# Kernel optimization log

Hardware: AMD Instinct MI355X
Metric: run time of the kernel (lower is better)

## Reference

```python
import jax
import jax.numpy as jnp
from jax import lax
import numpy as np


D_MODEL = 2048
BATCH = 1
SEQ = 16384
DEPTH = 1

CHUNK = 64
Q_BLOCK = 128
ROPE_THETA = 10000.0
EPS = 1e-6
MIX_WIDTH = D_MODEL
HEAD_DIM = 128
A_WIDTH = MIX_WIDTH // 2
B_WIDTH = MIX_WIDTH - A_WIDTH
A_HEADS = A_WIDTH // HEAD_DIM
B_HEADS = B_WIDTH // HEAD_DIM
IDX_HEADS = 16
IDX_DIM = 64
TOPK_MAX = 256
SPLITS = (A_WIDTH, A_WIDTH, A_WIDTH, A_WIDTH, IDX_HEADS * IDX_DIM, IDX_DIM, IDX_HEADS,
          B_WIDTH, B_WIDTH, B_WIDTH, B_WIDTH)
N_IN = sum(SPLITS)


def rms_norm(t, g):
    tf = t.astype(jnp.float32)
    y = tf * lax.rsqrt(jnp.mean(tf * tf, axis=-1, keepdims=True) + EPS)
    return (y * g.astype(jnp.float32)).astype(t.dtype)


def rope(t, pos):
    half = t.shape[-1] // 2
    inv_freq = ROPE_THETA ** (-jnp.arange(half, dtype=jnp.float32) / half)
    ang = pos.astype(jnp.float32)[:, :, None, None] * inv_freq
    cos, sin = jnp.cos(ang), jnp.sin(ang)
    tf = t.astype(jnp.float32)
    t1, t2 = tf[..., :half], tf[..., half:]
    return jnp.concatenate([t1 * cos - t2 * sin, t2 * cos + t1 * sin], axis=-1).astype(t.dtype)


def dsa_sparse_attention(q, k, v, q_idx, k_idx, w_idx):
    bsz, seq, n_heads, head_dim = q.shape
    n_sel = min(TOPK_MAX, seq // 4)
    key_pos = jnp.arange(seq)
    idx_scale = IDX_DIM ** -0.5
    att_scale = head_dim ** -0.5
    k_idx32 = k_idx.astype(jnp.float32)

    def one_block(blk):
        start = blk * Q_BLOCK
        qb = lax.dynamic_slice_in_dim(q, start, Q_BLOCK, axis=1)
        qib = lax.dynamic_slice_in_dim(q_idx, start, Q_BLOCK, axis=1).astype(jnp.float32)
        wb = lax.dynamic_slice_in_dim(w_idx, start, Q_BLOCK, axis=1).astype(jnp.float32)
        q_pos = start + jnp.arange(Q_BLOCK)
        limit = (q_pos // CHUNK + 1) * CHUNK
        admissible = key_pos[None, :] < limit[:, None]
        logits = jnp.einsum('bqhd,bsd->bqhs', qib, k_idx32) * idx_scale
        score = jnp.einsum('bqhs,bqh->bqs', jax.nn.relu(logits), wb)
        score = jnp.where(admissible[None], score, -jnp.inf)
        _, sel = lax.top_k(score, n_sel)
        sel_ok = sel < limit[None, :, None]
        kg = jax.vmap(lambda kk, ii: kk[ii])(k, sel)
        vg = jax.vmap(lambda vv, ii: vv[ii])(v, sel)
        s = jnp.einsum('bqhd,bqnhd->bqhn', qb, kg).astype(jnp.float32) * att_scale
        s = jnp.where(sel_ok[:, :, None, :], s, -jnp.inf)
        p = jax.nn.softmax(s, axis=-1)
        return jnp.einsum('bqhn,bqnhd->bqhd', p.astype(v.dtype), vg)

    out = lax.map(one_block, jnp.arange(seq // Q_BLOCK))
    return jnp.moveaxis(out, 0, 1).reshape(bsz, seq, n_heads, head_dim)


def hgrn2_recurrence(q, f_pre, i_in, lower_bound):
    bsz, seq, n_heads, d = q.shape
    n_chunks = seq // CHUNK

    def to_chunks(t):
        return t.astype(jnp.float32).reshape(bsz, n_chunks, CHUNK, n_heads, d).transpose(0, 3, 1, 2, 4)

    lb = lower_bound.astype(jnp.float32)[None, :, None, None, :]
    qc = jax.nn.silu(to_chunks(q))
    forget = lb + (1.0 - lb) * jax.nn.sigmoid(to_chunks(f_pre))
    kc = 1.0 - forget
    vc = to_chunks(i_in)
    b = jnp.cumsum(jnp.log(forget), axis=3)
    b_mid = b[:, :, :, CHUNK // 2 - 1:CHUNK // 2, :]
    b_last = b[:, :, :, -1:, :]
    causal = jnp.tril(jnp.ones((CHUNK, CHUNK), dtype=bool))
    a = jnp.einsum('bhncd,bhnsd->bhncs', qc * jnp.exp(b - b_mid), kc * jnp.exp(b_mid - b))
    a = jnp.where(causal, a, 0.0)
    o_intra = jnp.einsum('bhncs,bhnse->bhnce', a, vc)
    chunk_state = jnp.einsum('bhnsd,bhnse->bhnde', kc * jnp.exp(b_last - b), vc)
    chunk_decay = jnp.exp(b_last[:, :, :, 0, :])

    def step(state, inp):
        ds, dec = inp
        return state * dec[..., None] + ds, state

    _, prev = lax.scan(step, jnp.zeros((bsz, n_heads, d, d), jnp.float32),
                       (jnp.moveaxis(chunk_state, 2, 0), jnp.moveaxis(chunk_decay, 2, 0)))
    prev = jnp.moveaxis(prev, 0, 2)
    o_inter = jnp.einsum('bhncd,bhnde->bhnce', qc * jnp.exp(b), prev)
    o = (o_intra + o_inter).transpose(0, 2, 3, 1, 4).reshape(bsz, seq, n_heads, d)
    return o.astype(q.dtype)


def setup_inputs(seed: int = 0) -> dict:
    key = jax.random.key(seed)
    ks = jax.random.split(key, 14)
    x = jax.random.normal(ks[0], (BATCH, SEQ, D_MODEL), jnp.float32)
    c = jax.random.normal(ks[1], (BATCH, D_MODEL), jnp.float32)
    offset = jax.random.randint(ks[2], (BATCH, 1), 0, 4096, dtype=jnp.int32)
    positions = (offset + jnp.arange(SEQ, dtype=jnp.int32)[None, :]).astype(jnp.int32)
    ada_w = jax.random.normal(ks[3], (DEPTH, D_MODEL, 3 * D_MODEL), jnp.float32) * (0.5 * D_MODEL ** -0.5)
    ada_b = 0.02 * jax.random.normal(ks[4], (DEPTH, 3 * D_MODEL), jnp.float32)
    norm_g = 1.0 + 0.02 * jax.random.normal(ks[5], (DEPTH, D_MODEL), jnp.float32)
    w_in = jax.random.normal(ks[6], (DEPTH, D_MODEL, N_IN), jnp.float32) * D_MODEL ** -0.5
    q_norm_g = 1.0 + 0.02 * jax.random.normal(ks[7], (DEPTH, HEAD_DIM), jnp.float32)
    k_norm_g = 1.0 + 0.02 * jax.random.normal(ks[8], (DEPTH, HEAD_DIM), jnp.float32)
    idx_k_norm_g = 1.0 + 0.02 * jax.random.normal(ks[9], (DEPTH, IDX_DIM), jnp.float32)
    hgrn_lb_logits = 0.1 * jax.random.normal(ks[10], (DEPTH + 1, B_WIDTH), jnp.float32)
    hgrn_norm_g = 1.0 + 0.02 * jax.random.normal(ks[11], (DEPTH, HEAD_DIM), jnp.float32)
    w_out = jax.random.normal(ks[12], (DEPTH, MIX_WIDTH, D_MODEL), jnp.float32) * MIX_WIDTH ** -0.5
    return {'x': x, 'c': c, 'positions': positions, 'ada_w': ada_w, 'ada_b': ada_b,
            'norm_g': norm_g, 'w_in': w_in, 'q_norm_g': q_norm_g, 'k_norm_g': k_norm_g,
            'idx_k_norm_g': idx_k_norm_g, 'hgrn_lb_logits': hgrn_lb_logits,
            'hgrn_norm_g': hgrn_norm_g, 'w_out': w_out}


def reference(x, c, positions, ada_w, ada_b, norm_g, w_in, q_norm_g, k_norm_g, idx_k_norm_g,
              hgrn_lb_logits, hgrn_norm_g, w_out):
    bsz, seq, _ = x.shape
    lower_bounds = jnp.cumsum(jax.nn.softmax(hgrn_lb_logits.astype(jnp.float32), axis=0), axis=0)
    offsets = np.cumsum(SPLITS)[:-1].tolist()
    for layer in range(DEPTH):
        mod = jax.nn.silu(c) @ ada_w[layer] + ada_b[layer]
        shift, scale, gate = jnp.split(mod, 3, axis=-1)
        h = rms_norm(x, norm_g[layer]) * (1.0 + scale[:, None, :]) + shift[:, None, :]
        proj = h @ w_in[layer]
        a_q, a_k, a_v, a_g, i_q, i_k, i_w, r_q, r_f, r_i, r_g = jnp.split(proj, offsets, axis=-1)

        q = rope(rms_norm(a_q.reshape(bsz, seq, A_HEADS, HEAD_DIM), q_norm_g[layer]), positions)
        k = rope(rms_norm(a_k.reshape(bsz, seq, A_HEADS, HEAD_DIM), k_norm_g[layer]), positions)
        v = a_v.reshape(bsz, seq, A_HEADS, HEAD_DIM)
        qi = rope(i_q.reshape(bsz, seq, IDX_HEADS, IDX_DIM), positions)
        ki = rope(rms_norm(i_k, idx_k_norm_g[layer])[:, :, None, :], positions)[:, :, 0, :]
        wi = i_w * (IDX_HEADS ** -0.5)
        o_a = dsa_sparse_attention(q, k, v, qi, ki, wi).reshape(bsz, seq, A_WIDTH) * jax.nn.silu(a_g)

        lb = lower_bounds[layer].reshape(B_HEADS, HEAD_DIM)
        o_r = hgrn2_recurrence(r_q.reshape(bsz, seq, B_HEADS, HEAD_DIM),
                               r_f.reshape(bsz, seq, B_HEADS, HEAD_DIM),
                               r_i.reshape(bsz, seq, B_HEADS, HEAD_DIM), lb)
        o_r = rms_norm(o_r, hgrn_norm_g[layer]).reshape(bsz, seq, B_WIDTH) * jax.nn.silu(r_g)

        mix = jnp.concatenate([o_a, o_r], axis=-1) @ w_out[layer]
        x = x + gate[:, None, :] * mix
    return x
```

## Files before the change

kernel.hip:

```cpp
#include <hip/hip_runtime.h>
#include <hip/hip_cooperative_groups.h>
#include <cstdio>
#include <cstdint>
#include <cmath>
#include <cstring>
namespace cg = cooperative_groups;
namespace pg8 {
#define PG8_LAS __attribute__((address_space(3)))
typedef unsigned short bf16_t;
typedef short bf16x8 __attribute__((ext_vector_type(8)));
typedef float f32x4 __attribute__((ext_vector_type(4)));
typedef unsigned u32x4 __attribute__((ext_vector_type(4)));
constexpr int BM = 256, BK = 64, HALF = 128, HTB = HALF * BK * 2  , STAGE_BYTES = 8 * HTB, NXCD = 8, WGM = 8;

__host__ __device__ __forceinline__ int lds_byte(int r, int c) { const int st = (r >> 4) * 2 + (c >> 5), rr = r & 15, cc = c & 31, ob = rr * 64 + cc * 2; return st * 1024 + (ob ^ (((ob >> 9) & 1) << 5)); }
__host__ __device__ __forceinline__ void stage_rc(int b, int& R, int& C) { const int st = b / 1024, sb = b % 1024, swz = sb ^ (((sb >> 9) & 1) << 5); R = (st >> 1) * 16 + swz / 64; C = (st & 1) * 32 + (swz % 64) / 2; }
__host__ __device__ __forceinline__ int perm32(int rho) { const int n = rho >> 4, i = rho & 15; return 8 * (i >> 2) + 4 * n + (i & 3); }

struct Unit { int pm, pn; };
struct Gemm { const bf16_t* A; const bf16_t* Bt; int M, N, K; };

struct StaticOrder {
    int nM, nN, nwg, G, c;
    __host__ __device__ void init(int M, int N, int G_, int c_) { nM = M / BM; nN = N / BM; nwg = nM * nN; G = G_; c = c_; }
// ... 135 lines not shown
        if (wr == 1) PG8_BAR;
        PG8_WAIT_V(2); PG8_BAR;
        PG8_STAGE(PG8_SB(1, 0), cB + kstep, voffB); PG8_STAGE(PG8_SA(1, 0), cA + kstep, voffA); PG8_STAGE(PG8_SB(1, 1), cB + hstep + kstep, voffB);
        PG8_WAIT_V(6); PG8_BAR;
    } else {
        PG8_STAGE(PG8_SB(0, 0), cB, voffB); PG8_STAGE(PG8_SA(0, 0), cA, voffA); PG8_STAGE(PG8_SB(0, 1), cB + hstep, voffB); PG8_STAGE(PG8_SA(0, 1), cA + hstep, voffA);
        if (wr == 1) PG8_BAR;
        PG8_WAIT_V(4); PG8_BAR;
        PG8_STAGE(PG8_SB(1, 0), cB + kstep, voffB); PG8_STAGE(PG8_SA(1, 0), cA + kstep, voffA); PG8_STAGE(PG8_SB(1, 1), cB + hstep + kstep, voffB);
        PG8_WAIT_V(6); PG8_BAR;
    }
    for (;;) {
        const bool has_next = S.next(ui + 1, nxt);
        const char* nA = has_next ? (const char*)g.A + (size_t)nxt.pm * tstep : cA; const char* nB = has_next ? (const char*)g.Bt + (size_t)nxt.pn * tstep : cB;
        for (int t = 0; t < nt; t += 2) {
            const bool last = (t == nt - 2);
            const char* a1 = cA + (size_t)(t + 1) * kstep;
            const char* a2 = last ? nA : cA + (size_t)(t + 2) * kstep; const char* b2 = last ? nB : cB + (size_t)(t + 2) * kstep;
            const char* a3 = a2 + kstep; const char* b3 = b2 + kstep;
            if (last && has_next) S.a_ready(nxt);
            if constexpr (SP2) {
            PG8_LDB(B0, 0, 0); PG8_LDB(B1, 0, 1); PG8_SCHED; PG8_LDA(At, 0, 0); PG8_STAGE(PG8_SA(1, 1), a1 + hstep, voffA);
            PG8_WAIT_V(8); PG8_WAIT_L(0); PG8_BAR; PG8_MMA(0, 0, At, B0); PG8_MMA(0, 1, At, B1); PG8_BAR; PG8_SCHED;
            PG8_LDA(At, 0, 1); PG8_STAGE(PG8_SB(0, 0), b2, voffB); PG8_STAGE(PG8_SB(0, 1), b2 + hstep, voffB); PG8_STAGE(PG8_SA(0, 0), a2, voffA);
            PG8_WAIT_V(8); PG8_WAIT_L(0); PG8_BAR; PG8_MMA(1, 0, At, B0); PG8_MMA(1, 1, At, B1); PG8_BAR; PG8_SCHED;
            PG8_LDB(B0, 1, 0); PG8_LDB(B1, 1, 1); PG8_SCHED; PG8_LDA(At, 1, 0); PG8_STAGE(PG8_SA(0, 1), a2 + hstep, voffA);
            PG8_WAIT_V(8); PG8_WAIT_L(0); PG8_BAR; PG8_MMA(0, 0, At, B0); PG8_MMA(0, 1, At, B1); PG8_BAR; PG8_SCHED;
            PG8_LDA(At, 1, 1); PG8_STAGE(PG8_SB(1, 0), b3, voffB); PG8_STAGE(PG8_SB(1, 1), b3 + hstep, voffB); PG8_STAGE(PG8_SA(1, 0), a3, voffA);
            PG8_WAIT_V(8); PG8_WAIT_L(0); PG8_BAR; PG8_MMA(1, 0, At, B0); PG8_MMA(1, 1, At, B1); PG8_BAR; PG8_SCHED;
            } else {
            PG8_LDB(B0, 0, 0); PG8_SCHED; PG8_LDA(At, 0, 0); PG8_STAGE(PG8_SA(1, 1), a1 + hstep, voffA);
            PG8_WAIT_L(8); PG8_BAR; PG8_WAIT_L(0); PG8_MMA(0, 0, At, B0); PG8_BAR; PG8_SCHED;
            PG8_LDB(B1, 0, 1); PG8_STAGE(PG8_SB(0, 0), b2, voffB);
            PG8_BAR; PG8_WAIT_L(0); PG8_MMA(0, 1, At, B1); PG8_BAR;
            PG8_LDA(At, 0, 1); PG8_STAGE(PG8_SA(0, 0), a2, voffA);
            PG8_BAR; PG8_WAIT_L(0); PG8_MMA(1, 0, At, B0); PG8_BAR; PG8_SCHED;
            PG8_STAGE(PG8_SB(0, 1), b2 + hstep, voffB);
            PG8_WAIT_V(6); PG8_BAR; PG8_MMA(1, 1, At, B1); PG8_BAR;
            PG8_LDB(B0, 1, 0); PG8_SCHED; PG8_LDA(At, 1, 0); PG8_STAGE(PG8_SA(0, 1), a2 + hstep, voffA);
            PG8_WAIT_L(8); PG8_BAR; PG8_WAIT_L(0); PG8_MMA(0, 0, At, B0); PG8_BAR; PG8_SCHED;
            PG8_LDB(B1, 1, 1); PG8_STAGE(PG8_SB(1, 0), b3, voffB);
            PG8_BAR; PG8_WAIT_L(0); PG8_MMA(0, 1, At, B1); PG8_BAR;
            PG8_LDA(At, 1, 1); PG8_STAGE(PG8_SA(1, 0), a3, voffA);
            PG8_BAR; PG8_WAIT_L(0); PG8_MMA(1, 0, At, B0); PG8_BAR; PG8_SCHED;
            PG8_STAGE(PG8_SB(1, 1), b3 + hstep, voffB);
            PG8_WAIT_V(6); PG8_BAR; PG8_MMA(1, 1, At, B1); PG8_BAR;
            }
        }
        if constexpr (ALIGN_EPI) { if (wr == 0) PG8_BAR; }
        if constexpr (!Epi::AFTER_DRAIN) { E(acc, cur, wr, wc, fr, fq); S.done(cur); }
        if (!has_next) break;
#pragma unroll
        for (int a = 0; a < 2; ++a)
#pragma unroll
            for (int b = 0; b < 2; ++b)
#pragma unroll
                for (int m = 0; m < 4; ++m)
#pragma unroll
                    for (int n = 0; n < 2; ++n) acc[a][b][m][n] = (f32x4){0.f, 0.f, 0.f, 0.f};
        cur = nxt; cA = nA; cB = nB; ++ui;
        if constexpr (ALIGN_EPI) { if (wr == 1) PG8_BAR; }
    }
    PG8_WAIT_V(0);
    if constexpr (!ALIGN_EPI) { if (wr == 0) PG8_BAR; }
    PG8_BAR;
    if constexpr (Epi::AFTER_DRAIN) { E.fused(acc, cur, wr, wc, fr, fq, lds, wid, lane); S.done(cur); }
#undef PG8_SA
#undef PG8_SB
#undef PG8_STAGE
#undef PG8_LDA
#undef PG8_LDB
#undef PG8_MMA
#undef PG8_WAIT_V
#undef PG8_WAIT_L
#undef PG8_BAR
#undef PG8_SCHED
}
}

constexpr int NWAVES = 8, NTHR = NWAVES * 64;
constexpr int SEQ = 16384, DM = 2048, HD = 128, AH = 8, BH = 8, IH = 16, ID = 64, NIN = 9296;
constexpr int NPROJ = 5376;
constexpr int NWROWS = NPROJ;
#ifndef FP8_HG
#define FP8_HG 2
#endif
constexpr int N8 = 4096 + (FP8_HG ? 1024 : 0);
constexpr float EPS = 1e-6f;
#ifndef MK_N_LAUNCHES
#define MK_N_LAUNCHES 1
#endif
constexpr int N_PHASES = 7;
#ifndef IXP_SCORE
#define IXP_SCORE 1
#endif
#ifndef IXP_TAIL
#define IXP_TAIL 1
#endif
#ifndef IXP_ATOM2
#define IXP_ATOM2 0
#endif
#ifndef REP_GEMM
#define REP_GEMM 1
#endif
#ifndef REP_IDX
#define REP_IDX 1
#endif
#ifndef REP_ATT
#define REP_ATT 1
#endif
#ifndef REP_HG
#define REP_HG 1
#endif
#ifndef REP_P0
#define REP_P0 1
#endif
#ifndef REP_OUT
#define REP_OUT 1
#endif
#ifndef REP_P01
#define REP_P01 1
#endif

constexpr size_t MiB = 1u << 20;
constexpr size_t WS_CTL = 0, CTL_ZERO_BYTES = 64 * 1024;
constexpr size_t WS_WIN = 1 * MiB;
constexpr size_t WS_WOUT = 39 * MiB;
constexpr size_t WS_H = 47 * MiB;
constexpr size_t WS_PROJ = 111 * MiB;
constexpr size_t PROJ_STRIDE = 32 * MiB;
constexpr size_t WS_TAIL = 367 * MiB;
constexpr size_t WS_VT = 375 * MiB;
constexpr size_t WS_MASK = 407 * MiB;
constexpr size_t WS_IKB = 439 * MiB;
constexpr size_t WS_GS = 441 * MiB;
constexpr size_t WS_GD = 457 * MiB;
constexpr size_t WS_KF = 391 * MiB;
constexpr size_t WS_H8 = 458 * MiB;
constexpr size_t WS_STAT = 490 * MiB;
constexpr size_t WS_W8 = 491 * MiB;
constexpr size_t WS_END = 503 * MiB;
enum { PB_Q = 0, PB_K = 1, PB_AG = 2, PB_QI = 3, PB_RQ = 4, PB_RF = 5, PB_RI = 6, PB_RG = 7 };

constexpr int LDS_BYTES = 157696;
constexpr int LDS_BARST = LDS_BYTES - 64;
constexpr size_t CTL_BAR_OFF = 32768;

#define LAS __attribute__((address_space(3)))
typedef unsigned short bf16;
typedef unsigned v4u __attribute__((ext_vector_type(4)));
typedef unsigned v2u __attribute__((ext_vector_type(2)));
typedef float f32x4 __attribute__((ext_vector_type(4)));
typedef float f32x16 __attribute__((ext_vector_type(16)));
typedef short bf16x8 __attribute__((ext_vector_type(8)));

__device__ __forceinline__ unsigned f2bf(float f) { unsigned u = __builtin_bit_cast(unsigned, f); return (u + 0x7fffu + ((u >> 16) & 1u)) >> 16; }
typedef float f32x2_t __attribute__((ext_vector_type(2))); typedef __bf16 bf16x2_t __attribute__((ext_vector_type(2)));
__device__ __forceinline__ unsigned pk2(float lo, float hi) { f32x2_t v = {lo, hi}; bf16x2_t b = __builtin_convertvector(v, bf16x2_t); return __builtin_bit_cast(unsigned, b); }
__device__ __forceinline__ float bflo(unsigned w) { return __builtin_bit_cast(float, w << 16); }
__device__ __forceinline__ float bfhi(unsigned w) { return __builtin_bit_cast(float, w & 0xffff0000u); }
__device__ __forceinline__ float wave_sum(float v) {
#pragma unroll
    for (int o = 1; o < 64; o <<= 1) v += __shfl_xor(v, o);
    return v;
}
__device__ __forceinline__ float relu1(float x) { const int xi = __builtin_bit_cast(int, x); return __builtin_bit_cast(float, xi > 0 ? xi : 0); }
__device__ __forceinline__ float sigmoidf_(float x) { return __builtin_amdgcn_rcpf(1.0f + __expf(-x)); }
__device__ __forceinline__ float siluf_(float x) { return x * __builtin_amdgcn_rcpf(1.0f + __expf(-x)); }
__device__ __forceinline__ void unpack8(const v4u w, float (&f)[8]) {
    f[0] = bflo(w.x); f[1] = bfhi(w.x); f[2] = bflo(w.y); f[3] = bfhi(w.y); f[4] = bflo(w.z); f[5] = bfhi(w.z); f[6] = bflo(w.w); f[7] = bfhi(w.w);
}
__device__ __forceinline__ v4u pack8(const float (&f)[8]) { v4u w; w.x = pk2(f[0], f[1]); w.y = pk2(f[2], f[3]); w.z = pk2(f[4], f[5]); w.w = pk2(f[6], f[7]); return w; }

struct Args {
    const float* x; const float* c; const int* pos; const float* ada_w; const float* ada_b; const float* norm_g; const float* w_in;
    const float* q_norm_g; const float* k_norm_g; const float* ik_norm_g; const float* lb_logits; const float* hgrn_norm_g; const float* w_out;
    float* out; unsigned char* ws;
    float invf_a[64]; float invf_i[32];
    int ph_lo, ph_hi, bar_region, pad0;
};

__device__ __forceinline__ void transpose_item(const float* W, int N, int K, int ocol0, int nvalid, bf16* WT, int drow0, LAS float* scr, int k0, int lane) {
#pragma unroll 8
    for (int i = 0; i < 32; ++i) { const int kk = 2 * i + (lane >> 5), cc = lane & 31;
        scr[kk * 33 + cc] = (cc < nvalid) ? W[(size_t)(k0 + kk) * N + ocol0 + cc] : 0.f; }
    asm volatile("s_waitcnt lgkmcnt(0)" ::: "memory");
    const int c = lane & 7;
#pragma unroll
    for (int j = 0; j < 4; ++j) { const int n = (lane >> 3) + 8 * j; const LAS float* s = scr + (8 * c) * 33 + n;
        v4u o; o.x = pk2(s[0 * 33], s[1 * 33]); o.y = pk2(s[2 * 33], s[3 * 33]); o.z = pk2(s[4 * 33], s[5 * 33]); o.w = pk2(s[6 * 33], s[7 * 33]);
        *(v4u*)(WT + (size_t)(drow0 + n) * K + k0 + 8 * c) = o; }
    asm volatile("s_waitcnt lgkmcnt(0)" ::: "memory");
}
__device__ __forceinline__ void phase0(const Args& a, LAS unsigned char* lds, int tid, int wave, int lane, bool do_gemv) {
    bf16* WIN = (bf16*)(a.ws + WS_WIN); bf16* WOUT = (bf16*)(a.ws + WS_WOUT);
    LAS float* scr = (LAS float*)(lds + wave * 8704);
    const int gw = blockIdx.x * NWAVES + wave, NGW = gridDim.x * NWAVES;
    constexpr int I_IN = (NWROWS / 32) * (DM / 64), I_OUT = (DM / 32) * (DM / 64), I_8 = (N8 / 32) * (DM / 64);
    unsigned char* W8 = (unsigned char*)(a.ws + WS_W8);
    auto decode = [&](int it, const float*& src, int& N, int& nv, int& kind, int& drow0, int& k0) {
        if (it < I_IN) { const int nb = it % (NWROWS / 32), kb = it / (NWROWS / 32); const int d0 = nb * 32; int o; nv = 32;
            if (d0 < 1024) o = 4096 + d0; else if (d0 < 5120) o = 5200 + (d0 - 1024);
            else { const int rel = d0 - 5120; o = 5120 + rel; nv = 80 - rel; nv = nv < 0 ? 0 : (nv > 32 ? 32 : nv); if (nv == 0) o = 0; }
            kind = 0; N = NIN; drow0 = d0; k0 = kb * 64; src = a.w_in + (size_t)k0 * NIN + o;
        } else if (it < I_IN + I_OUT) { const int r = it - I_IN; const int nb = r % (DM / 32), kb = r / (DM / 32);
            kind = 1; N = DM; nv = 32; drow0 = nb * 32; k0 = kb * 64; src = a.w_out + (size_t)k0 * DM + nb * 32;
        } else { const int r = it - I_IN - I_OUT; const int nb = r % (N8 / 32), kb = r / (N8 / 32);
            kind = 2; N = NIN; nv = 32; drow0 = nb * 32; k0 = kb * 64; src = a.w_in + (size_t)k0 * NIN + (nb < 128 ? nb * 32 : 5200 + 1024 * (FP8_HG - 1) + (nb - 128) * 32); }
    };
    const int ITOT = I_IN + I_OUT + I_8;
    float cur[32], nxv[32];
    const float* csrc = nullptr; int cN = 0, cnv = 0, ckind = 0, cdrow = 0, ck0 = 0;
    if (gw < ITOT) { decode(gw, csrc, cN, cnv, ckind, cdrow, ck0);
#pragma unroll
        for (int i = 0; i < 32; ++i) cur[i] = ((lane & 31) < cnv) ? csrc[(size_t)(2 * i + (lane >> 5)) * cN + (lane & 31)] : 0.f; }
    for (int it = gw; it < ITOT; it += NGW) {
        const float* nsrc = nullptr; int nN = 0, nnv = 0, nkind = 0, ndrow = 0, nk0 = 0;
        if (it + NGW < ITOT) { decode(it + NGW, nsrc, nN, nnv, nkind, ndrow, nk0);
#pragma unroll
            for (int i = 0; i < 32; ++i) nxv[i] = ((lane & 31) < nnv) ? nsrc[(size_t)(2 * i + (lane >> 5)) * nN + (lane & 31)] : 0.f; }
#pragma unroll
        for (int i = 0; i < 32; ++i) scr[(2 * i + (lane >> 5)) * 33 + (lane & 31)] = cur[i];
        asm volatile("s_waitcnt lgkmcnt(0)" ::: "memory");
        if (ckind < 2) { bf16* WT = ckind ? WOUT : WIN; const int c = lane & 7;
#pragma unroll
            for (int j = 0; j < 4; ++j) { const int n = (lane >> 3) + 8 * j; const LAS float* sq = scr + (8 * c) * 33 + n;
                v4u o; o.x = pk2(sq[0 * 33], sq[1 * 33]); o.y = pk2(sq[2 * 33], sq[3 * 33]); o.z = pk2(sq[4 * 33], sq[5 * 33]); o.w = pk2(sq[6 * 33], sq[7 * 33]);
                *(v4u*)(WT + (size_t)(cdrow + n) * DM + ck0 + 8 * c) = o; }
        } else { const int n = lane >> 1, hf = lane & 1; const LAS float* sp = scr + (32 * hf) * 33 + n; v4u w0, w1; int t_;
#define W8PK(D, I) t_ = __builtin_amdgcn_cvt_pk_fp8_f32(sp[(I) * 33] * 32.f, sp[((I) + 1) * 33] * 32.f, 0, false); t_ = __builtin_amdgcn_cvt_pk_fp8_f32(sp[((I) + 2) * 33] * 32.f, sp[((I) + 3) * 33] * 32.f, t_, true); D = (unsigned)t_
            W8PK(w0.x, 0); W8PK(w0.y, 4); W8PK(w0.z, 8); W8PK(w0.w, 12); W8PK(w1.x, 16); W8PK(w1.y, 20); W8PK(w1.z, 24); W8PK(w1.w, 28);
#undef W8PK
            unsigned char* dst = W8 + (size_t)(cdrow + n) * DM + ck0 + 32 * hf;
            *(v4u*)dst = w0; *(v4u*)(dst + 16) = w1; }
        asm volatile("s_waitcnt lgkmcnt(0)" ::: "memory");
#pragma unroll
        for (int i = 0; i < 32; ++i) cur[i] = nxv[i];
        csrc = nsrc; cN = nN; cnv = nnv; ckind = nkind; cdrow = ndrow; ck0 = nk0;
    }
    float* mod = (float*)(a.ws + WS_CTL);
    if (do_gemv) for (int kb = blockIdx.x; kb < DM / 8; kb += gridDim.x) {
        f32x4 acc[3];
#pragma unroll
        for (int j = 0; j < 3; ++j) acc[j] = (f32x4){0.f, 0.f, 0.f, 0.f};
#pragma unroll
        for (int r = 0; r < 8; ++r) { const float s = siluf_(a.c[kb * 8 + r]); const f32x4* wr = (const f32x4*)(a.ada_w + (size_t)(kb * 8 + r) * (3 * DM));
#pragma unroll
            for (int j = 0; j < 3; ++j) acc[j] += s * wr[tid + 512 * j]; }
#pragma unroll
        for (int j = 0; j < 3; ++j) { const int c0 = 4 * (tid + 512 * j);
            if (kb == 0) acc[j] += *(const f32x4*)(a.ada_b + c0);
            atomicAdd(mod + c0 + 0, acc[j][0]); atomicAdd(mod + c0 + 1, acc[j][1]); atomicAdd(mod + c0 + 2, acc[j][2]); atomicAdd(mod + c0 + 3, acc[j][3]); }
    }
}

__device__ __forceinline__ void phase1(const Args& a, int wave, int lane) {
    const float* mod = (const float*)(a.ws + WS_CTL); bf16* H = (bf16*)(a.ws + WS_H);
    const int gw = blockIdx.x * NWAVES + wave, NGW = gridDim.x * NWAVES;
    if (gw >= SEQ) return;
    f32x4 fa[8], fb[8];
#pragma unroll
    for (int j = 0; j < 8; ++j) { const int c0 = 4 * lane + 256 * j;
        const f32x4 g = *(const f32x4*)(a.norm_g + c0), sh = *(const f32x4*)(mod + c0), sc = *(const f32x4*)(mod + DM + c0);
        fa[j] = g * (sc + 1.0f); fb[j] = sh; }
    f32x4 v[8], nx[8];
    { const f32x4* xr = (const f32x4*)(a.x + (size_t)gw * DM) + lane;
#pragma unroll
      for (int j = 0; j < 8; ++j) v[j] = xr[64 * j]; }
    for (int m = gw; m < SEQ; m += NGW) {
        if (m + NGW < SEQ) { const f32x4* xn = (const f32x4*)(a.x + (size_t)(m + NGW) * DM) + lane;
#pragma unroll
            for (int j = 0; j < 8; ++j) nx[j] = xn[64 * j]; }
        float s = 0.f;
#pragma unroll
        for (int j = 0; j < 8; ++j) s += (v[j][0] * v[j][0] + v[j][1] * v[j][1]) + (v[j][2] * v[j][2] + v[j][3] * v[j][3]);
        const float rstd = rsqrtf(wave_sum(s) * (1.f / DM) + EPS);
        v2u* o8 = (v2u*)(H + (size_t)m * DM) + lane; unsigned* h8 = (unsigned*)(a.ws + WS_H8 + (size_t)m * DM) + lane;
#pragma unroll
        for (int j = 0; j < 8; ++j) {
            const f32x4 y = (v[j] * rstd) * fa[j] + fb[j];
            v2u w; w.x = pk2(y[0], y[1]); w.y = pk2(y[2], y[3]); o8[64 * j] = w;
            int t_ = __builtin_amdgcn_cvt_pk_fp8_f32(y[0], y[1], 0, false); t_ = __builtin_amdgcn_cvt_pk_fp8_f32(y[2], y[3], t_, true); h8[64 * j] = (unsigned)t_; }
#pragma unroll
        for (int j = 0; j < 8; ++j) v[j] = nx[j];
    }
}

__device__ __forceinline__ void rope_cs(float posf, const float* invf, int d0, float (&cs)[8], float (&sn)[8]) {
#pragma unroll
    for (int e = 0; e < 8; ++e) { const float ang = posf * invf[d0 + e];
        double fr = (double)ang * 0.15915494309189535; fr = fr - __builtin_rint(fr); const float f = (float)fr;
// ... 380 lines not shown
typedef int v4i_t __attribute__((ext_vector_type(4)));
__device__ __forceinline__ v8i_t frag8(const LAS unsigned char* p) { const v4i_t a = *(const LAS v4i_t*)p, b = *(const LAS v4i_t*)(p + 1024); return (v8i_t){a[0], a[1], a[2], a[3], b[0], b[1], b[2], b[3]}; }
__device__ __forceinline__ void attn_phase(const Args& a, LAS unsigned char* lds, int tid, int wave, int lane) {
    const bf16* Q = (const bf16*)(a.ws + WS_PROJ + PB_Q * PROJ_STRIDE); const unsigned char* K8 = (const unsigned char*)(a.ws + WS_KF);
    const bf16* AG = (const bf16*)(a.ws + WS_PROJ + PB_AG * PROJ_STRIDE); const unsigned char* V8 = (const unsigned char*)(a.ws + WS_VT);
    const unsigned* MASK = (const unsigned*)(a.ws + WS_MASK); bf16* MIX = (bf16*)(a.ws + WS_H);
    const int qi = lane & 31, hi = lane >> 5;
    constexpr int SC1 = 0x7f7f7f7f;
    constexpr float POFF = 6.0f;
    LAS unsigned* lut = (LAS unsigned*)(lds + 32768);
    if (tid < 16) lut[tid] = ((tid & 1) ? 0xffu : 0u) | ((tid & 2) ? 0xff00u : 0u) | ((tid & 4) ? 0xff0000u : 0u) | ((tid & 8) ? 0xff000000u : 0u);
    __syncthreads();
    for (int it = blockIdx.x; it < 512; it += gridDim.x) {
        const int hd = it & 7, kk = it >> 3; const int qb = (kk < 32) ? kk : (95 - kk);
        const int q0 = 256 * qb + 32 * wave; const int Lw = 64 * ((q0 >> 6) + 1); const int nT = 4 * (qb + 1);
        v8i_t bq[2];
#pragma unroll
        for (int ks = 0; ks < 2; ++ks) { const v4u* qp = (const v4u*)(Q + (size_t)(q0 + qi) * 1024 + hd * 128 + 64 * ks + 32 * hi);
#pragma unroll
            for (int c4 = 0; c4 < 4; ++c4) { float f[8]; unpack8(qp[c4], f); int t_;
                t_ = __builtin_amdgcn_cvt_pk_fp8_f32(f[0], f[1], 0, false); t_ = __builtin_amdgcn_cvt_pk_fp8_f32(f[2], f[3], t_, true); bq[ks][2 * c4] = t_;
                t_ = __builtin_amdgcn_cvt_pk_fp8_f32(f[4], f[5], 0, false); t_ = __builtin_amdgcn_cvt_pk_fp8_f32(f[6], f[7], t_, true); bq[ks][2 * c4 + 1] = t_; } }
        f32x16 o[4];
#pragma unroll
        for (int db = 0; db < 4; ++db)
#pragma unroll
            for (int t = 0; t < 16; ++t) o[db][t] = 0.f;
        f32x16 osum, cneg;
#pragma unroll
        for (int t = 0; t < 16; ++t) { osum[t] = 0.f; cneg[t] = 60.5f - 4.0f * POFF; }
        asm volatile("" : "+v"(cneg));
        const v8i_t ones8 = {0x38383838, 0x38383838, 0x38383838, 0x38383838, 0x38383838, 0x38383838, 0x38383838, 0x38383838};
        const unsigned long long* mrow8 = (const unsigned long long*)(MASK + (size_t)(q0 + qi) * 512);
        const v4u* kg = (const v4u*)(K8 + (size_t)hd * 512 * 4096) + tid;
        const v4u* vg = (const v4u*)(V8 + (size_t)hd * 256 * 8192) + tid;
#define AT_ITER(T_, RK, RV, MWC) do { const int Tc = (T_); \
            LAS unsigned char* buf = lds + (Tc & 1) * 16384; \
            *(LAS v4u*)(buf + tid * 16) = RK; *(LAS v4u*)(buf + 8192 + tid * 16) = RV; \
            const unsigned long long mw = MWC; \
            __syncthreads(); \
            if (Tc + 2 < nT) { RK = kg[(Tc + 2) * 512]; RV = vg[(Tc + 2) * 512]; MWC = mrow8[Tc + 2]; } \
            if (64 * Tc < Lw) { \
                f32x16 S[2]; \
                _Pragma("unroll") for (int st = 0; st < 2; ++st) { const LAS unsigned char* kb = buf + st * 4096 + lane * 16; \
                    f32x16 c0 = __builtin_amdgcn_mfma_scale_f32_32x32x64_f8f6f4(frag8(kb), bq[0], cneg, 0, 0, 0, SC1, 0, SC1); \
                    S[st] = __builtin_amdgcn_mfma_scale_f32_32x32x64_f8f6f4(frag8(kb + 2048), bq[1], c0, 0, 0, 0, SC1, 0, SC1); } \
                v8i_t pb; \
                _Pragma("unroll") for (int st = 0; st < 2; ++st) { \
                    const unsigned mw32 = st ? (unsigned)(mw >> 32) : (unsigned)mw; \
                      \
                      \
                    const unsigned mwh = mw32 >> (8 * hi); \
                    _Pragma("unroll") for (int i4 = 0; i4 < 4; ++i4) { unsigned t_ = __builtin_amdgcn_cvt_pk_u8_f32(S[st][4 * i4], 0u, 0u); t_ = __builtin_amdgcn_cvt_pk_u8_f32(S[st][4 * i4 + 1], 1u, t_); \
                        t_ = __builtin_amdgcn_cvt_pk_u8_f32(S[st][4 * i4 + 2], 2u, t_); t_ = __builtin_amdgcn_cvt_pk_u8_f32(S[st][4 * i4 + 3], 3u, t_); \
                        const unsigned nib_ = __builtin_amdgcn_ubfe(mwh, 4 * (i4 & 1) + 16 * (i4 >> 1), 4); \
                        pb[4 * st + i4] = (int)(t_ & lut[nib_]); } \
                } \
                _Pragma("unroll") for (int db = 0; db < 4; ++db) o[db] = __builtin_amdgcn_mfma_scale_f32_32x32x64_f8f6f4(frag8(buf + 8192 + db * 2048 + lane * 16), pb, o[db], 0, 1, 0, SC1, 0, SC1); \
                osum = __builtin_amdgcn_mfma_scale_f32_32x32x64_f8f6f4(ones8, pb, osum, 0, 1, 0, SC1, 0, SC1); \
            } } while (0)
        v4u rkA = kg[0], rvA = vg[0], rkB = kg[512], rvB = vg[512];
        unsigned long long mwA = mrow8[0], mwB = mrow8[1];
        for (int T = 0; T < nT; T += 2) { AT_ITER(T, rkA, rvA, mwA); AT_ITER(T + 1, rkB, rvB, mwB); }
#undef AT_ITER
        const float inv = osum[0] > 0.f ? 1.0f / osum[0] : 0.f;
        const size_t m = (size_t)(q0 + qi);
#pragma unroll
        for (int db = 0; db < 4; ++db)
#pragma unroll
            for (int tq = 0; tq < 4; tq += 2) { v2u pk[2];
#pragma unroll
                for (int k2 = 0; k2 < 2; ++k2) { const int d0 = hd * 128 + 32 * db + 8 * (tq + k2) + 4 * hi; const int t0_ = 4 * (tq + k2);
                    const v2u g = *(const v2u*)(AG + m * 1024 + d0);
                    const float y0 = o[db][t0_ + 0] * inv * siluf_(bflo(g.x)), y1 = o[db][t0_ + 1] * inv * siluf_(bfhi(g.x));
                    const float y2 = o[db][t0_ + 2] * inv * siluf_(bflo(g.y)), y3 = o[db][t0_ + 3] * inv * siluf_(bfhi(g.y));
                    pk[k2].x = pk2(y0, y1); pk[k2].y = pk2(y2, y3); }
                auto rx = __builtin_amdgcn_permlane32_swap(pk[0].x, pk[1].x, false, false); auto ry = __builtin_amdgcn_permlane32_swap(pk[0].y, pk[1].y, false, false);
                v4u w; w.x = rx[0]; w.y = ry[0]; w.z = rx[1]; w.w = ry[1];
                *(v4u*)(MIX + m * DM + hd * 128 + 32 * db + 8 * tq + 8 * hi) = w; }
    }
}

constexpr int G8_RS = 144, G8_OP = 256 * G8_RS, G8_STAGE = 2 * G8_OP;
static_assert(2 * G8_STAGE <= LDS_BARST, "fp8 GEMM LDS");
__device__ __forceinline__ v8i_t g8_frag(const LAS unsigned char* p) { const v4i_t a = *(const LAS v4i_t*)p, b = *(const LAS v4i_t*)(p + 16); return (v8i_t){a[0], a[1], a[2], a[3], b[0], b[1], b[2], b[3]}; }
struct SkipOrder {
    pg8::StaticOrder S; int lo;
    __device__ __forceinline__ bool next(int i, pg8::Unit& u) const { if (!S.next(i, u)) return false; if (u.pn >= lo) u.pn += 4; return true; }
    __device__ __forceinline__ void a_ready(const pg8::Unit&) const {}
    __device__ __forceinline__ void done(const pg8::Unit&) const {}
};
template <bool VT>
__device__ __forceinline__ void g8_phase(const Args& a, LAS unsigned char* lds, int tid, int wave, int lane) {
    const unsigned char* H8 = (const unsigned char*)(a.ws + WS_H8); const unsigned char* W8 = (const unsigned char*)(a.ws + WS_W8);
    bf16* PROJ = (bf16*)(a.ws + WS_PROJ); unsigned char* V8 = (unsigned char*)(a.ws + WS_VT);
    const int r = lane & 31, hi = lane >> 5, wr = wave >> 2, wc = wave & 3;
    constexpr int SC1 = 0x7f7f7f7f, SCW = 0x7a7a7a7a;
    const int srow = (tid >> 3) & 63, spiece = tid & 7;
    const int soff0 = srow * DM + spiece * 16, doff0 = srow * G8_RS + spiece * 16;
#define G8_SOFF(i) (soff0 + ((i) & 3) * 64 * DM)
#define G8_DOFF(i) (((i) >> 2) * G8_OP + doff0 + ((i) & 3) * 64 * G8_RS)
    const bool bal = VT && gridDim.x == 256;
    const int nti = (VT ? 4 : 12 + (FP8_HG ? 4 : 0)) * (SEQ / 256);
    for (int k0 = 0; ; ++k0) {
        int it;
        if (bal) { const int w = (int)blockIdx.x; if (w < 64 || k0 > 1 || (k0 == 1 && w >= 128)) break; it = (k0 == 0) ? (w - 64) : (192 + w - 64); }
        else { it = (int)blockIdx.x + k0 * (int)gridDim.x; if (it >= nti) break; }
        const int pm = it & 63; int pn = it >> 6; if (VT) pn += 8; else if (pn >= 8) pn += 4;
        const unsigned char* Ag = H8 + (size_t)(256 * pm) * DM; const unsigned char* Bg = W8 + (size_t)(256 * pn) * DM;
        constexpr bool vt = VT;
        f32x16 acc[4][2];
#pragma unroll
        for (int mt = 0; mt < 4; ++mt)
#pragma unroll
            for (int nt = 0; nt < 2; ++nt)
#pragma unroll
                for (int t = 0; t < 16; ++t) acc[mt][nt][t] = 0.f;
        v4u rg[8];
#pragma unroll
        for (int i = 0; i < 8; ++i) rg[i] = *(const v4u*)((i < 4 ? Ag : Bg) + G8_SOFF(i));
        for (int ks = 0; ks < DM / 128; ++ks) {
            LAS unsigned char* buf = lds + (ks & 1) * G8_STAGE;
#pragma unroll
            for (int i = 0; i < 8; ++i) *(LAS v4u*)(buf + G8_DOFF(i)) = rg[i];
            __syncthreads();
            if (ks + 1 < DM / 128) {
#pragma unroll
                for (int i = 0; i < 8; ++i) rg[i] = *(const v4u*)((i < 4 ? Ag : Bg) + G8_SOFF(i) + 128 * (ks + 1)); }
            const LAS unsigned char* tokp = buf + (128 * wr + r) * G8_RS + 32 * hi;
            const LAS unsigned char* wgtp = buf + G8_OP + (64 * wc + r) * G8_RS + 32 * hi;
#pragma unroll
            for (int kk = 0; kk < 2; ++kk) {
                v8i_t fw[2];
#pragma unroll
                for (int nt = 0; nt < 2; ++nt) fw[nt] = g8_frag(wgtp + nt * 32 * G8_RS + 64 * kk);
#pragma unroll
                for (int mt = 0; mt < 4; ++mt) { const v8i_t ft = g8_frag(tokp + mt * 32 * G8_RS + 64 * kk);
                    if (vt) {
#pragma unroll
                        for (int nt = 0; nt < 2; ++nt) acc[mt][nt] = __builtin_amdgcn_mfma_scale_f32_32x32x64_f8f6f4(ft, fw[nt], acc[mt][nt], 0, 0, 0, SC1, 0, SCW);
                    } else {
#pragma unroll
                        for (int nt = 0; nt < 2; ++nt) acc[mt][nt] = __builtin_amdgcn_mfma_scale_f32_32x32x64_f8f6f4(fw[nt], ft, acc[mt][nt], 0, 0, 0, SCW, 0, SC1);
                    } }
            }
        }
        if (vt) {
#pragma unroll
            for (int nt = 0; nt < 2; ++nt) { const int R = 256 * (pn - 8) + 64 * wc + 32 * nt + r; const int hd = R >> 7, db = (R & 127) >> 5;
#pragma unroll
                for (int mt = 0; mt < 4; ++mt) { const int blk = 4 * pm + 2 * wr + (mt >> 1);
                    unsigned char* base = V8 + ((((size_t)(hd * 256 + blk) * 4 + db) * 2 + (mt & 1)) * 64 + r) * 16 + 4 * hi;
#pragma unroll
                    for (int tq = 0; tq < 4; ++tq) { int t_ = __builtin_amdgcn_cvt_pk_fp8_f32(acc[mt][nt][4 * tq], acc[mt][nt][4 * tq + 1], 0, false); t_ = __builtin_amdgcn_cvt_pk_fp8_f32(acc[mt][nt][4 * tq + 2], acc[mt][nt][4 * tq + 3], t_, true);
                        *(unsigned*)(base + (tq & 1) * 32 * 16 + 8 * (tq >> 1)) = (unsigned)t_; } } }
        } else {
            const int bufi = pn < 4 ? PB_Q : (pn < 8 ? PB_K : (pn < 16 ? PB_AG : PB_RQ + FP8_HG - 1));
            bf16* ob = PROJ + (size_t)bufi * (PROJ_STRIDE / 2) + 256 * (pn & 3) + 64 * wc + 8 * hi;
#pragma unroll
            for (int mt = 0; mt < 4; ++mt) { bf16* orow = ob + (size_t)(256 * pm + 128 * wr + 32 * mt + r) * 1024;
#pragma unroll
                for (int nt = 0; nt < 2; ++nt)
#pragma unroll
                    for (int tq = 0; tq < 4; tq += 2) {
                        unsigned ax = pk2(acc[mt][nt][4 * tq], acc[mt][nt][4 * tq + 1]), ay = pk2(acc[mt][nt][4 * tq + 2], acc[mt][nt][4 * tq + 3]);
                        unsigned bx = pk2(acc[mt][nt][4 * tq + 4], acc[mt][nt][4 * tq + 5]), by = pk2(acc[mt][nt][4 * tq + 6], acc[mt][nt][4 * tq + 7]);
                        auto rx = __builtin_amdgcn_permlane32_swap(ax, bx, false, false); auto ry = __builtin_amdgcn_permlane32_swap(ay, by, false, false);
                        v4u w; w.x = rx[0]; w.y = ry[0]; w.z = rx[1]; w.w = ry[1];
                        *(v4u*)(orow + 32 * nt + 8 * tq) = w; } }
        }
        __syncthreads();
    }
}

#define XB_TMO      128
#define XB_XCNT(j)  (256  + 64 * (j))
#define XB_XSUB(j)  (1280 + 64 * (j))
#define XB_XGEN(j)  (2304 + 64 * (j))
#define XB_TOP      3328
#define XB_TOPGEN   3392
#define XCD_BAR_WORDS 3456
#define XB_SPIN_CAP (1u << 18)

__device__ __forceinline__ unsigned xb_ld(unsigned* p)              { return __hip_atomic_load(p, __ATOMIC_RELAXED, __HIP_MEMORY_SCOPE_AGENT); }
__device__ __forceinline__ unsigned xb_add(unsigned* p, unsigned v) { return __hip_atomic_fetch_add(p, v, __ATOMIC_RELAXED, __HIP_MEMORY_SCOPE_AGENT); }
__device__ __forceinline__ unsigned xb_xcc_id() { return (unsigned)__builtin_amdgcn_s_getreg((3 << 11) | 20) & 0xFu; }
#define XB_SPIN(cond, bar) do { unsigned _sp = 0; while (cond) { __builtin_amdgcn_s_sleep(1); \
    if ((++_sp & 255u) == 0u) { if (xb_ld(&(bar)[XB_TMO])) break; if (_sp > XB_SPIN_CAP) { atomicAdd(&(bar)[XB_TMO], 1u); break; } } } } while (0)

struct XcdBarrier {
    unsigned* bar; unsigned x;
    volatile LAS unsigned* st;
};

__device__ __forceinline__ XcdBarrier xcd_barrier_post(unsigned* bar, volatile LAS unsigned* st) {
    XcdBarrier b; b.bar = bar; b.x = xb_xcc_id(); b.st = st;
    if (threadIdx.x == 0) (void)xb_add(&bar[XB_XCNT(b.x)], 1u);
    return b;
}
__device__ __forceinline__ void xcd_barrier_complete(unsigned* bar, unsigned x, unsigned& nloc, unsigned& nx) {
    const unsigned G = gridDim.x * gridDim.y * gridDim.z;
    unsigned sum, cnt, mine, sp = 0u;
    for (;;) {
        sum = 0u; cnt = 0u; mine = 0u;
#pragma unroll
        for (unsigned j = 0; j < 16; ++j) { const unsigned c = xb_ld(&bar[XB_XCNT(j)]); sum += c; cnt += (c > 0u) ? 1u : 0u; mine = (j == x) ? c : mine; }
        if (sum == G) break;
        __builtin_amdgcn_s_sleep(1);
        if ((++sp & 255u) == 0u) { if (xb_ld(&bar[XB_TMO])) break; if (sp > XB_SPIN_CAP) { atomicAdd(&bar[XB_TMO], 1u); break; } }
    }
    nloc = mine > 0u ? mine : 1u; nx = cnt > 0u ? cnt : 1u;
}

__device__ __forceinline__ void xcd_barrier(const XcdBarrier& b) {
    asm volatile("s_waitcnt vmcnt(0)" ::: "memory");
    __syncthreads();
    if (threadIdx.x == 0) {
        unsigned* bar = b.bar;
        __builtin_amdgcn_s_waitcnt(0);
        unsigned nloc = b.st[0], nx = b.st[1];
        if (nloc == 0u) { xcd_barrier_complete(bar, b.x, nloc, nx); b.st[0] = nloc; b.st[1] = nx; }
        const unsigned old = xb_add(&bar[XB_XSUB(b.x)], 1u);
        const unsigned gen = old / nloc;
        if (old + 1u == (gen + 1u) * nloc) {
            __builtin_amdgcn_fence(__ATOMIC_RELEASE, "agent");
            asm volatile("s_waitcnt vmcnt(0)" ::: "memory");
            const unsigned og = xb_add(&bar[XB_TOP], 1u);
            const unsigned tg = og / nx;
            if (og + 1u == (tg + 1u) * nx) xb_add(&bar[XB_TOPGEN], 1u);
            else XB_SPIN(xb_ld(&bar[XB_TOPGEN]) == tg, bar);
            __builtin_amdgcn_fence(__ATOMIC_ACQUIRE, "agent");
            xb_add(&bar[XB_XGEN(b.x)], 1u);
            asm volatile("s_waitcnt vmcnt(0)" ::: "memory");
        } else {
            XB_SPIN(xb_ld(&bar[XB_XGEN(b.x)]) == gen, bar);
            __builtin_amdgcn_fence(__ATOMIC_ACQUIRE, "agent");
            asm volatile("s_waitcnt vmcnt(0)" ::: "memory");
        }
    }
    __syncthreads();
}

__global__ void __launch_bounds__(NTHR, 2) mk_fwd(Args a) {
    extern __shared__ __attribute__((aligned(16))) unsigned char lds_raw[];
    LAS unsigned char* lds = (LAS unsigned char*)lds_raw;
    const int tid = threadIdx.x, lane = tid & 63, wave = __builtin_amdgcn_readfirstlane(tid >> 6);
    const int lo = a.ph_lo, hi = a.ph_hi;
#define IN(k) (lo <= (k) && (k) < hi)
    if (tid < 16) ((LAS unsigned*)(lds + LDS_BARST))[tid] = 0u;
    __syncthreads();
    XcdBarrier gbar = xcd_barrier_post((unsigned*)(a.ws + WS_CTL + CTL_BAR_OFF + (size_t)a.bar_region * 16384), (volatile LAS unsigned*)(lds + LDS_BARST));
#define SEAM(k) do { if (IN(k) && IN((k) + 1)) { xcd_barrier(gbar); } } while (0)
#ifdef PROBE_SYNCS
    for (int i = 0; i < PROBE_SYNCS; ++i) xcd_barrier(gbar);
#endif
    if (IN(0)) { for (int rep = 0; rep < REP_P0; ++rep) { phase0(a, lds, tid, wave, lane, rep == 0); __syncthreads(); } }
    SEAM(0);
    if (IN(1)) { for (int rep = 0; rep < REP_P01; ++rep) phase1(a, wave, lane); }
    SEAM(1);
    if (IN(2)) for (int rep = 0; rep < REP_GEMM; ++rep) {
        {
            pg8::Gemm g{(const pg8::bf16_t*)(a.ws + WS_H), (const pg8::bf16_t*)(a.ws + WS_WIN), SEQ, NPROJ, DM}; SkipOrder S; S.S.init(SEQ, NPROJ - (FP8_HG ? 1024 : 0), gridDim.x, (int)blockIdx.x);
            S.lo = FP8_HG ? 4 * FP8_HG : 1 << 20;
            pg8::EpiProj E{(pg8::bf16_t*)(a.ws + WS_PROJ) + (size_t)PB_QI * (PROJ_STRIDE / 2), PROJ_STRIDE / 2, (float*)(a.ws + WS_TAIL)};
            pg8::gemm_phase<pg8::EpiProj, SkipOrder, true, true>(lds, g, S, E);
        }
        __syncthreads();
        g8_phase<false>(a, lds, tid, wave, lane);
        g8_phase<true>(a, lds, tid, wave, lane);
    }
    SEAM(2);
    if (IN(3)) {
        phase3_post(a, wave, lane);
        for (int rep = 0; rep < REP_HG; ++rep) for (int u = blockIdx.x; u < BH * HG_NG; u += gridDim.x) { hgrn_unit<false>(a, lds, u & 7, u >> 3, tid, wave, lane); __syncthreads(); }
    }
    SEAM(3);
    if (IN(4)) {
#ifdef MK_DUP_PHASE
        if (lo != 4)
#endif
        hgrn_scan(a, tid);
        for (int rep = 0; rep < REP_IDX; ++rep) indexer_phase(a, lds, tid, wave, lane);
    }
    SEAM(4);
    if (IN(5)) {
        for (int rep = 0; rep < REP_ATT; ++rep) attn_phase(a, lds, tid, wave, lane);
        __syncthreads();
        for (int rep = 0; rep < REP_HG; ++rep) for (int u = blockIdx.x; u < BH * HG_NG; u += gridDim.x) { hgrn_unit<true>(a, lds, u & 7, u >> 3, tid, wave, lane); __syncthreads(); }
    }
    SEAM(5);
    if (IN(6)) for (int rep = 0; rep < REP_OUT; ++rep) {
        pg8::Gemm g{(const pg8::bf16_t*)(a.ws + WS_H), (const pg8::bf16_t*)(a.ws + WS_WOUT), SEQ, DM, DM}; pg8::StaticOrder S; S.init(SEQ, DM, gridDim.x, (int)blockIdx.x);
        pg8::EpiOut E{a.x, (const float*)(a.ws + WS_CTL) + 2 * DM, a.out, DM};
        pg8::gemm_phase<pg8::EpiOut, pg8::StaticOrder, true, true>(lds, g, S, E);
    }
#undef IN
#undef SEAM
}

extern "C" void kernel_launch(void* const* d_in, const int* in_sizes, int n_in, void* d_out, int out_size, void* d_ws, size_t ws_size, hipStream_t stream) {
    static int grid = 0;
    if (grid == 0) {
        int dev = 0, cus = 0, per_cu = 0;
        if (n_in != 13 || out_size != SEQ * DM || ws_size < WS_END) { fprintf(stderr, "kernel_launch: unexpected shapes (n_in %d out %d ws %zu)\n", n_in, out_size, ws_size); grid = -1; return; }
        hipGetDevice(&dev); hipDeviceGetAttribute(&cus, hipDeviceAttributeMultiprocessorCount, dev);
        hipFuncSetAttribute((const void*)mk_fwd, hipFuncAttributeMaxDynamicSharedMemorySize, LDS_BYTES);
        hipOccupancyMaxActiveBlocksPerMultiprocessor(&per_cu, (const void*)mk_fwd, NTHR, LDS_BYTES);
        if (per_cu < 1) { fprintf(stderr, "kernel_launch: occupancy query says %d blocks per CU\n", per_cu); per_cu = 1; }
        (void)hipGetLastError();
        grid = cus;
    }
    if (grid < 0) return;
    hipMemsetAsync((char*)d_ws + WS_CTL, 0, CTL_ZERO_BYTES, stream);
    Args a;
    memset(&a, 0, sizeof(a));
    a.x = (const float*)d_in[0]; a.c = (const float*)d_in[1]; a.pos = (const int*)d_in[2]; a.ada_w = (const float*)d_in[3]; a.ada_b = (const float*)d_in[4];
    a.norm_g = (const float*)d_in[5]; a.w_in = (const float*)d_in[6]; a.q_norm_g = (const float*)d_in[7]; a.k_norm_g = (const float*)d_in[8]; a.ik_norm_g = (const float*)d_in[9];
    a.lb_logits = (const float*)d_in[10]; a.hgrn_norm_g = (const float*)d_in[11]; a.w_out = (const float*)d_in[12];
    a.out = (float*)d_out; a.ws = (unsigned char*)d_ws;
    for (int d = 0; d < 64; ++d) a.invf_a[d] = (float)std::pow(10000.0, -(double)d / 64.0);
    for (int d = 0; d < 32; ++d) a.invf_i[d] = (float)std::pow(10000.0, -(double)d / 32.0);
#if MK_N_LAUNCHES == 1
#ifdef MK_DUP_PHASE
    {
        void* args[] = {&a};
        a.ph_lo = 0; a.ph_hi = MK_DUP_PHASE + 1;
        (void)hipLaunchCooperativeKernel((const void*)mk_fwd, dim3(grid), dim3(NTHR), args, LDS_BYTES, stream);
        a.ph_lo = MK_DUP_PHASE; a.ph_hi = N_PHASES; a.bar_region = 1;
        (void)hipLaunchCooperativeKernel((const void*)mk_fwd, dim3(grid), dim3(NTHR), args, LDS_BYTES, stream);
    }
#else
    a.ph_lo = 0; a.ph_hi = N_PHASES;
    void* args[] = {&a};
    hipError_t e = hipLaunchCooperativeKernel((const void*)mk_fwd, dim3(grid), dim3(NTHR), args, LDS_BYTES, stream);
    if (e != hipSuccess) fprintf(stderr, "kernel_launch: cooperative launch failed: %s (grid %d)\n", hipGetErrorString(e), grid);
#endif
#else
    for (int p = 0; p < N_PHASES; ++p) { a.ph_lo = p; a.ph_hi = p + 1; hipLaunchKernelGGL(mk_fwd, dim3(grid), dim3(NTHR), LDS_BYTES, stream, a); }
#endif
}
```

Measured before the change: 1.632 ms.

## Move HGRN projection back to bf16 GEMM and use direct-to-LDS loads in fp8 GEMM

Drops the FP8_HG path, so one HGRN projection block is computed by the bf16 projection GEMM again instead of the fp8 GEMM, and the fp8 weight conversion shrinks to 4096 rows. The fp8 GEMM main loop now uses global_load_lds to stage tiles straight into an XOR-swizzled LDS layout, replacing the register round-trip and padded row stride. This removes VGPR staging and LDS write instructions in the fp8 loop. In exchange, more columns run at bf16 rate, and the loop waits on vmcnt(0) before each barrier.

```diff
diff --git a/kernel.hip b/kernel.hip
--- a/kernel.hip
+++ b/kernel.hip
@@ -241,10 +241,7 @@
 constexpr int SEQ = 16384, DM = 2048, HD = 128, AH = 8, BH = 8, IH = 16, ID = 64, NIN = 9296;
 constexpr int NPROJ = 5376;
 constexpr int NWROWS = NPROJ;
-#ifndef FP8_HG
-#define FP8_HG 2
-#endif
-constexpr int N8 = 4096 + (FP8_HG ? 1024 : 0);
+constexpr int N8 = 4096;
 constexpr float EPS = 1e-6f;
 #ifndef MK_N_LAUNCHES
 #define MK_N_LAUNCHES 1
@@ -298,7 +295,7 @@
 constexpr size_t WS_H8 = 458 * MiB;
 constexpr size_t WS_STAT = 490 * MiB;
 constexpr size_t WS_W8 = 491 * MiB;
-constexpr size_t WS_END = 503 * MiB;
+constexpr size_t WS_END = 499 * MiB;
 enum { PB_Q = 0, PB_K = 1, PB_AG = 2, PB_QI = 3, PB_RQ = 4, PB_RF = 5, PB_RI = 6, PB_RG = 7 };
 
 constexpr int LDS_BYTES = 157696;
@@ -365,7 +362,7 @@
         } else if (it < I_IN + I_OUT) { const int r = it - I_IN; const int nb = r % (DM / 32), kb = r / (DM / 32);
             kind = 1; N = DM; nv = 32; drow0 = nb * 32; k0 = kb * 64; src = a.w_out + (size_t)k0 * DM + nb * 32;
         } else { const int r = it - I_IN - I_OUT; const int nb = r % (N8 / 32), kb = r / (N8 / 32);
-            kind = 2; N = NIN; nv = 32; drow0 = nb * 32; k0 = kb * 64; src = a.w_in + (size_t)k0 * NIN + (nb < 128 ? nb * 32 : 5200 + 1024 * (FP8_HG - 1) + (nb - 128) * 32); }
+            kind = 2; N = NIN; nv = 32; drow0 = nb * 32; k0 = kb * 64; src = a.w_in + (size_t)k0 * NIN + nb * 32; }
     };
     const int ITOT = I_IN + I_OUT + I_8;
     float cur[32], nxv[32];
@@ -912,26 +909,23 @@
 }
 
 constexpr int G8_RS = 144, G8_OP = 256 * G8_RS, G8_STAGE = 2 * G8_OP;
-static_assert(2 * G8_STAGE <= LDS_BARST, "fp8 GEMM LDS");
+static_assert(2 * 65536 <= LDS_BARST, "fp8 GEMM LDS");
+__device__ __forceinline__ v8i_t g8_frag2(const LAS unsigned char* rowp, int xa, int xb) { const v4i_t a = *(const LAS v4i_t*)(rowp + xa), b = *(const LAS v4i_t*)(rowp + xb); return (v8i_t){a[0], a[1], a[2], a[3], b[0], b[1], b[2], b[3]}; }
 __device__ __forceinline__ v8i_t g8_frag(const LAS unsigned char* p) { const v4i_t a = *(const LAS v4i_t*)p, b = *(const LAS v4i_t*)(p + 16); return (v8i_t){a[0], a[1], a[2], a[3], b[0], b[1], b[2], b[3]}; }
-struct SkipOrder {
-    pg8::StaticOrder S; int lo;
-    __device__ __forceinline__ bool next(int i, pg8::Unit& u) const { if (!S.next(i, u)) return false; if (u.pn >= lo) u.pn += 4; return true; }
-    __device__ __forceinline__ void a_ready(const pg8::Unit&) const {}
-    __device__ __forceinline__ void done(const pg8::Unit&) const {}
-};
 template <bool VT>
 __device__ __forceinline__ void g8_phase(const Args& a, LAS unsigned char* lds, int tid, int wave, int lane) {
     const unsigned char* H8 = (const unsigned char*)(a.ws + WS_H8); const unsigned char* W8 = (const unsigned char*)(a.ws + WS_W8);
     bf16* PROJ = (bf16*)(a.ws + WS_PROJ); unsigned char* V8 = (unsigned char*)(a.ws + WS_VT);
     const int r = lane & 31, hi = lane >> 5, wr = wave >> 2, wc = wave & 3;
     constexpr int SC1 = 0x7f7f7f7f, SCW = 0x7a7a7a7a;
-    const int srow = (tid >> 3) & 63, spiece = tid & 7;
-    const int soff0 = srow * DM + spiece * 16, doff0 = srow * G8_RS + spiece * 16;
+    const int srow = (tid >> 3) & 63;
+    const int soff0 = srow * DM + (((lane & 7) ^ (4 * (wave & 1) + (lane >> 4))) << 4);
 #define G8_SOFF(i) (soff0 + ((i) & 3) * 64 * DM)
-#define G8_DOFF(i) (((i) >> 2) * G8_OP + doff0 + ((i) & 3) * 64 * G8_RS)
+#define G8_ISSUE(KS, ST) do { LAS unsigned char* sb_ = lds + (ST) * 65536 + wave * 1024; _Pragma("unroll") for (int i = 0; i < 8; ++i) \
+        __builtin_amdgcn_global_load_lds((const unsigned*)((i < 4 ? Ag : Bg) + G8_SOFF(i) + 128 * (KS)), (LAS unsigned*)(sb_ + (i >> 2) * 32768 + (i & 3) * 8192), 16, 0, 0); } while (0)
+    const int xo0 = ((2 * hi) ^ ((r >> 1) & 7)) << 4;
     const bool bal = VT && gridDim.x == 256;
-    const int nti = (VT ? 4 : 12 + (FP8_HG ? 4 : 0)) * (SEQ / 256);
+    const int nti = (VT ? 4 : 12) * (SEQ / 256);
     for (int k0 = 0; ; ++k0) {
         int it;
         if (bal) { const int w = (int)blockIdx.x; if (w < 64 || k0 > 1 || (k0 == 1 && w >= 128)) break; it = (k0 == 0) ? (w - 64) : (192 + w - 64); }
@@ -946,26 +940,20 @@
             for (int nt = 0; nt < 2; ++nt)
 #pragma unroll
                 for (int t = 0; t < 16; ++t) acc[mt][nt][t] = 0.f;
-        v4u rg[8];
-#pragma unroll
-        for (int i = 0; i < 8; ++i) rg[i] = *(const v4u*)((i < 4 ? Ag : Bg) + G8_SOFF(i));
+        G8_ISSUE(0, 0);
         for (int ks = 0; ks < DM / 128; ++ks) {
-            LAS unsigned char* buf = lds + (ks & 1) * G8_STAGE;
-#pragma unroll
-            for (int i = 0; i < 8; ++i) *(LAS v4u*)(buf + G8_DOFF(i)) = rg[i];
-            __syncthreads();
-            if (ks + 1 < DM / 128) {
-#pragma unroll
-                for (int i = 0; i < 8; ++i) rg[i] = *(const v4u*)((i < 4 ? Ag : Bg) + G8_SOFF(i) + 128 * (ks + 1)); }
-            const LAS unsigned char* tokp = buf + (128 * wr + r) * G8_RS + 32 * hi;
-            const LAS unsigned char* wgtp = buf + G8_OP + (64 * wc + r) * G8_RS + 32 * hi;
-#pragma unroll
-            for (int kk = 0; kk < 2; ++kk) {
+            asm volatile("s_waitcnt vmcnt(0) lgkmcnt(0)" ::: "memory"); __builtin_amdgcn_s_barrier();
+            if (ks + 1 < DM / 128) G8_ISSUE(ks + 1, (ks + 1) & 1);
+            const LAS unsigned char* buf = lds + (ks & 1) * 65536;
+            const LAS unsigned char* tokp = buf + (128 * wr + r) * 128;
+            const LAS unsigned char* wgtp = buf + 32768 + (64 * wc + r) * 128;
+#pragma unroll
+            for (int kk = 0; kk < 2; ++kk) { const int xa = xo0 ^ (64 * kk), xb = xa ^ 16;
                 v8i_t fw[2];
 #pragma unroll
-                for (int nt = 0; nt < 2; ++nt) fw[nt] = g8_frag(wgtp + nt * 32 * G8_RS + 64 * kk);
-#pragma unroll
-                for (int mt = 0; mt < 4; ++mt) { const v8i_t ft = g8_frag(tokp + mt * 32 * G8_RS + 64 * kk);
+                for (int nt = 0; nt < 2; ++nt) fw[nt] = g8_frag2(wgtp + nt * 32 * 128, xa, xb);
+#pragma unroll
+                for (int mt = 0; mt < 4; ++mt) { const v8i_t ft = g8_frag2(tokp + mt * 32 * 128, xa, xb);
                     if (vt) {
 #pragma unroll
                         for (int nt = 0; nt < 2; ++nt) acc[mt][nt] = __builtin_amdgcn_mfma_scale_f32_32x32x64_f8f6f4(ft, fw[nt], acc[mt][nt], 0, 0, 0, SC1, 0, SCW);
@@ -985,7 +973,7 @@
                     for (int tq = 0; tq < 4; ++tq) { int t_ = __builtin_amdgcn_cvt_pk_fp8_f32(acc[mt][nt][4 * tq], acc[mt][nt][4 * tq + 1], 0, false); t_ = __builtin_amdgcn_cvt_pk_fp8_f32(acc[mt][nt][4 * tq + 2], acc[mt][nt][4 * tq + 3], t_, true);
                         *(unsigned*)(base + (tq & 1) * 32 * 16 + 8 * (tq >> 1)) = (unsigned)t_; } } }
         } else {
-            const int bufi = pn < 4 ? PB_Q : (pn < 8 ? PB_K : (pn < 16 ? PB_AG : PB_RQ + FP8_HG - 1));
+            const int bufi = pn < 4 ? PB_Q : (pn < 8 ? PB_K : PB_AG);
             bf16* ob = PROJ + (size_t)bufi * (PROJ_STRIDE / 2) + 256 * (pn & 3) + 64 * wc + 8 * hi;
 #pragma unroll
             for (int mt = 0; mt < 4; ++mt) { bf16* orow = ob + (size_t)(256 * pm + 128 * wr + 32 * mt + r) * 1024;
@@ -1090,10 +1078,9 @@
     SEAM(1);
     if (IN(2)) for (int rep = 0; rep < REP_GEMM; ++rep) {
         {
-            pg8::Gemm g{(const pg8::bf16_t*)(a.ws + WS_H), (const pg8::bf16_t*)(a.ws + WS_WIN), SEQ, NPROJ, DM}; SkipOrder S; S.S.init(SEQ, NPROJ - (FP8_HG ? 1024 : 0), gridDim.x, (int)blockIdx.x);
-            S.lo = FP8_HG ? 4 * FP8_HG : 1 << 20;
+            pg8::Gemm g{(const pg8::bf16_t*)(a.ws + WS_H), (const pg8::bf16_t*)(a.ws + WS_WIN), SEQ, NPROJ, DM}; pg8::StaticOrder S; S.init(SEQ, NPROJ, gridDim.x, (int)blockIdx.x);
             pg8::EpiProj E{(pg8::bf16_t*)(a.ws + WS_PROJ) + (size_t)PB_QI * (PROJ_STRIDE / 2), PROJ_STRIDE / 2, (float*)(a.ws + WS_TAIL)};
-            pg8::gemm_phase<pg8::EpiProj, SkipOrder, true, true>(lds, g, S, E);
+            pg8::gemm_phase<pg8::EpiProj, pg8::StaticOrder, true, true>(lds, g, S, E);
         }
         __syncthreads();
         g8_phase<false>(a, lds, tid, wave, lane);
```

Result: faster. 1.557 ms, median of 2 (-4.6%).
